# Kernel tuning notes

Hardware: AMD Instinct MI355X
Metric: run time of the kernel (lower is better)

The kernel has to match this reference:

```python
"""Four-layer conditioned hybrid decoder trunk (YOCO-style dual path).

Layers 0..N_A-1 (self-decoder): macaron half SwiGLU -> MoBA block-sparse attention -> macaron half SwiGLU.
After the last MoBA layer one shared, conditioned K/V set for all dilated branches is projected from the
residual stream. Layers N_A..DEPTH-1 (cross-decoder): macaron half SwiGLU -> LongNet-style dilated
sliding-window attention reading the shared K/V (own queries per layer) -> macaron half SwiGLU.
Every sub-layer: RMSNorm + adaLN shift/scale from c, gated residual add. Final RMSNorm.

Inputs:  x (BATCH, SEQ, D_MODEL) float32, c (BATCH, D_MODEL) float32, weights.
Output:  (BATCH, SEQ, D_MODEL).
"""
import jax, jax.numpy as jnp
from jax import lax

D_MODEL = 1024
BATCH = 8
SEQ = 2048
DEPTH = 4

HEAD_DIM = 64
N_HEADS = D_MODEL // HEAD_DIM
ATTN_DIM = N_HEADS * HEAD_DIM
D_FF = 256 * ((8 * D_MODEL // 3 + 255) // 256)
ROPE_THETA = 10000.0
RMS_EPS = 1e-6
N_A_LAYERS = DEPTH // 2
N_B_LAYERS = DEPTH - N_A_LAYERS
MOBA_BLOCK = 256
MOBA_TOPK = 3
MOBA_Q_CHUNK = 16
DILATED_BRANCHES = ((128, 1), (512, 4), (2048, 16))
N_BRANCHES = len(DILATED_BRANCHES)
N_SUBLAYERS = 3


def rms_norm(x, g):
    x32 = x.astype(jnp.float32)
    y = x32 * lax.rsqrt(jnp.mean(x32 * x32, axis=-1, keepdims=True) + RMS_EPS)
    return (y * g.astype(jnp.float32)).astype(x.dtype)


def modulate(h, shift, scale):
    return h * (1 + scale[:, None, :]) + shift[:, None, :]


def rope_tables(seq_len):
    inv = 1.0 / (ROPE_THETA ** (jnp.arange(0, HEAD_DIM, 2, dtype=jnp.float32) / HEAD_DIM))
    ang = jnp.arange(seq_len, dtype=jnp.float32)[:, None] * inv[None, :]
    return jnp.cos(ang), jnp.sin(ang)


def apply_rope(x, cos, sin):
    x32 = x.astype(jnp.float32)
    x1, x2 = jnp.split(x32, 2, axis=-1)
    c = cos[None, :, None, :]
    s = sin[None, :, None, :]
    return jnp.concatenate([x1 * c - x2 * s, x2 * c + x1 * s], axis=-1).astype(x.dtype)


def swiglu(h, w_gate, w_up, w_down):
    return (jax.nn.silu(h @ w_gate) * (h @ w_up)) @ w_down


def moba_attention(q, k, v):
    B, S, H, Dh = q.shape
    nb = -(-S // MOBA_BLOCK)
    Sp = nb * MOBA_BLOCK
    pad = ((0, 0), (0, Sp - S), (0, 0), (0, 0))
    q, k, v = jnp.pad(q, pad), jnp.pad(k, pad), jnp.pad(v, pad)
    scale = Dh ** -0.5
    kb = k.reshape(B, nb, MOBA_BLOCK, H, Dh)
    vb = v.reshape(B, nb, MOBA_BLOCK, H, Dh)
    k_mean = jnp.mean(kb.astype(jnp.float32), axis=2)
    gate = jnp.einsum('bshd,bnhd->bshn', q.astype(jnp.float32), k_mean)
    q_block = jnp.arange(Sp) // MOBA_BLOCK
    past = jnp.arange(nb)[None, :] < q_block[:, None]
    gate = jnp.where(past[None, :, None, :], gate, -jnp.inf)
    n_sel = min(MOBA_TOPK, max(nb - 1, 1))
    top_val, top_idx = lax.top_k(gate, n_sel)
    sel_valid = top_val > -jnp.inf
    kb_t = kb.transpose(0, 3, 1, 2, 4)
    vb_t = vb.transpose(0, 3, 1, 2, 4)
    n_chunks = Sp // MOBA_Q_CHUNK

    def to_chunks(t):
        return t.reshape(B, n_chunks, MOBA_Q_CHUNK, *t.shape[2:]).swapaxes(0, 1)

    b_ix = jnp.arange(B)[:, None, None, None]
    h_ix = jnp.arange(H)[None, None, :, None]
    in_blk = jnp.arange(MOBA_BLOCK)

    def chunk_fn(args):
        start, qc, idx, valid = args
        blk = start // MOBA_BLOCK
        k_own = lax.dynamic_slice_in_dim(k, blk * MOBA_BLOCK, MOBA_BLOCK, axis=1)
        v_own = lax.dynamic_slice_in_dim(v, blk * MOBA_BLOCK, MOBA_BLOCK, axis=1)
        q_pos = start + jnp.arange(MOBA_Q_CHUNK)
        k_pos = blk * MOBA_BLOCK + in_blk
        s_own = jnp.einsum('bqhd,bkhd->bqhk', qc, k_own).astype(jnp.float32) * scale
        causal = (k_pos[None, :] <= q_pos[:, None])[None, :, None, :]
        s_own = jnp.where(causal, s_own, -jnp.inf)
        k_sel = kb_t[b_ix, h_ix, idx]
        v_sel = vb_t[b_ix, h_ix, idx]
        s_sel = jnp.einsum('bqhd,bqhnkd->bqhnk', qc, k_sel).astype(jnp.float32) * scale
        s_sel = jnp.where(valid[..., None], s_sel, -jnp.inf)
        s_sel = s_sel.reshape(B, MOBA_Q_CHUNK, H, n_sel * MOBA_BLOCK)
        p = jax.nn.softmax(jnp.concatenate([s_own, s_sel], axis=-1), axis=-1).astype(v.dtype)
        p_own = p[..., :MOBA_BLOCK]
        p_sel = p[..., MOBA_BLOCK:].reshape(B, MOBA_Q_CHUNK, H, n_sel, MOBA_BLOCK)
        return (jnp.einsum('bqhk,bkhd->bqhd', p_own, v_own)
                + jnp.einsum('bqhnk,bqhnkd->bqhd', p_sel, v_sel))

    starts = jnp.arange(n_chunks, dtype=jnp.int32) * MOBA_Q_CHUNK
    out = lax.map(chunk_fn, (starts, to_chunks(q), to_chunks(top_idx), to_chunks(sel_valid)))
    out = out.swapaxes(0, 1).reshape(B, Sp, H, Dh)
    return out[:, :S]


def moba_mixer(h, w_qkv, w_o, cos, sin):
    B, S, _ = h.shape
    qkv = (h @ w_qkv).reshape(B, S, 3, N_HEADS, HEAD_DIM)
    q = apply_rope(qkv[:, :, 0], cos, sin)
    k = apply_rope(qkv[:, :, 1], cos, sin)
    v = qkv[:, :, 2]
    return moba_attention(q, k, v).reshape(B, S, ATTN_DIM) @ w_o


def to_strided(x, d):
    B, S = x.shape[:2]
    return x.reshape(B, S // d, d, *x.shape[2:]).swapaxes(1, 2).reshape(B * d, S // d, *x.shape[2:])


def from_strided(x, d, B):
    L = x.shape[1]
    return x.reshape(B, d, L, *x.shape[2:]).swapaxes(1, 2).reshape(B, L * d, *x.shape[2:])


def band_kv(t, n_dist):
    N, L = t.shape[:2]
    nb = -(-L // n_dist)
    tp = jnp.pad(t, ((0, 0), (n_dist, nb * n_dist - L), (0, 0), (0, 0)))
    tb = tp.reshape(N, nb + 1, n_dist, *t.shape[2:])
    return jnp.concatenate([tb[:, :-1], tb[:, 1:]], axis=2)


def band_attention(q, k_band, v_band, n_dist):
    N, L, H, Dh = q.shape
    nb = k_band.shape[1]
    qb = jnp.pad(q, ((0, 0), (0, nb * n_dist - L), (0, 0), (0, 0))).reshape(N, nb, n_dist, H, Dh)
    s = jnp.einsum('nbqhd,nbkhd->nbhqk', qb, k_band).astype(jnp.float32) * (Dh ** -0.5)
    a = jnp.arange(n_dist)[:, None]
    j = jnp.arange(2 * n_dist)[None, :]
    blk = jnp.arange(nb)[:, None, None]
    allowed = (j >= a) & (j <= a + n_dist) & (blk * n_dist + j >= n_dist)
    s = jnp.where(allowed[None, :, None], s, -jnp.inf)
    m = jnp.max(s, axis=-1, keepdims=True)
    p = jnp.exp(s - m)
    l = jnp.sum(p, axis=-1, keepdims=True)
    o = jnp.einsum('nbhqk,nbkhd->nbqhd', (p / l).astype(v_band.dtype), v_band)
    lse = (m + jnp.log(l))[..., 0]
    o = o.reshape(N, nb * n_dist, H, Dh)[:, :L]
    lse = lse.transpose(0, 1, 3, 2).reshape(N, nb * n_dist, H)[:, :L]
    return o, lse


def shared_kv_bands(h, w_kv, cos, sin):
    B, S, _ = h.shape
    kv = (h @ w_kv).reshape(B, S, N_BRANCHES, 2, N_HEADS, HEAD_DIM)
    bands = []
    for g, (window, dil) in enumerate(DILATED_BRANCHES):
        n_dist = window // dil
        k = apply_rope(kv[:, :, g, 0], cos, sin)
        v = kv[:, :, g, 1]
        bands.append((band_kv(to_strided(k, dil), n_dist), band_kv(to_strided(v, dil), n_dist)))
    return bands


def dilated_mixer(h, w_q, w_o, kv_bands, cos, sin):
    B, S, _ = h.shape
    q = apply_rope((h @ w_q).reshape(B, S, N_BRANCHES * N_HEADS, HEAD_DIM), cos, sin)
    q = q.reshape(B, S, N_BRANCHES, N_HEADS, HEAD_DIM)
    outs, lses = [], []
    for g, (window, dil) in enumerate(DILATED_BRANCHES):
        k_band, v_band = kv_bands[g]
        o, lse = band_attention(to_strided(q[:, :, g], dil), k_band, v_band, window // dil)
        outs.append(from_strided(o, dil, B))
        lses.append(from_strided(lse, dil, B))
    w = jax.nn.softmax(jnp.stack(lses, axis=0), axis=0).astype(h.dtype)
    o = jnp.einsum('gbsh,gbshd->bshd', w, jnp.stack(outs, axis=0))
    return o.reshape(B, S, ATTN_DIM) @ w_o


def setup_inputs(seed: int = 0) -> dict:
    key = jax.random.key(seed)
    ks = jax.random.split(key, 17)
    D, F = D_MODEL, D_FF

    def w(k, shape, fan_in, gain=1.0):
        return jax.random.normal(k, shape, jnp.float32) * (gain * fan_in ** -0.5)

    def norm_gain(k, shape):
        return 1.0 + 0.05 * jax.random.normal(k, shape, jnp.float32)

    return {
        "x": jax.random.normal(ks[0], (BATCH, SEQ, D), jnp.float32),
        "c": jax.random.normal(ks[1], (BATCH, D), jnp.float32),
        "ada_w": w(ks[2], (DEPTH, D, N_SUBLAYERS * 3 * D), D, 0.5),
        "ada_b": 0.02 * jax.random.normal(ks[3], (DEPTH, N_SUBLAYERS * 3 * D), jnp.float32),
        "norm_g": norm_gain(ks[4], (DEPTH, N_SUBLAYERS, D)),
        "ffn_w_gate": w(ks[5], (DEPTH, 2, D, F), D),
        "ffn_w_up": w(ks[6], (DEPTH, 2, D, F), D),
        "ffn_w_down": w(ks[7], (DEPTH, 2, F, D), F),
        "moba_w_qkv": w(ks[8], (N_A_LAYERS, D, 3 * ATTN_DIM), D),
        "moba_w_o": w(ks[9], (N_A_LAYERS, ATTN_DIM, D), ATTN_DIM),
        "kv_ada_w": w(ks[10], (D, 2 * D), D, 0.5),
        "kv_ada_b": 0.02 * jax.random.normal(ks[11], (2 * D,), jnp.float32),
        "kv_norm_g": norm_gain(ks[12], (D,)),
        "kv_w": w(ks[13], (D, N_BRANCHES * 2 * ATTN_DIM), D),
        "dil_w_q": w(ks[14], (N_B_LAYERS, D, N_BRANCHES * ATTN_DIM), D),
        "dil_w_o": w(ks[15], (N_B_LAYERS, ATTN_DIM, D), ATTN_DIM),
        "final_g": norm_gain(ks[16], (D,)),
    }


def reference(x, c, ada_w, ada_b, norm_g, ffn_w_gate, ffn_w_up, ffn_w_down,
              moba_w_qkv, moba_w_o, kv_ada_w, kv_ada_b, kv_norm_g, kv_w,
              dil_w_q, dil_w_o, final_g):
    B, S, D = x.shape
    cos, sin = rope_tables(S)
    c_act = jax.nn.silu(c)
    kv_bands = None
    for layer in range(DEPTH):
        if layer == N_A_LAYERS:
            kv_mod = (c_act @ kv_ada_w + kv_ada_b).reshape(B, 2, D)
            h_kv = modulate(rms_norm(x, kv_norm_g), kv_mod[:, 0], kv_mod[:, 1])
            kv_bands = shared_kv_bands(h_kv, kv_w, cos, sin)
        mod = (c_act @ ada_w[layer] + ada_b[layer]).reshape(B, N_SUBLAYERS, 3, D)
        h = modulate(rms_norm(x, norm_g[layer, 0]), mod[:, 0, 0], mod[:, 0, 1])
        x = x + 0.5 * mod[:, 0, 2][:, None, :] * swiglu(h, ffn_w_gate[layer, 0], ffn_w_up[layer, 0], ffn_w_down[layer, 0])
        h = modulate(rms_norm(x, norm_g[layer, 1]), mod[:, 1, 0], mod[:, 1, 1])
        if layer < N_A_LAYERS:
            y = moba_mixer(h, moba_w_qkv[layer], moba_w_o[layer], cos, sin)
        else:
            lb = layer - N_A_LAYERS
            y = dilated_mixer(h, dil_w_q[lb], dil_w_o[lb], kv_bands, cos, sin)
        x = x + mod[:, 1, 2][:, None, :] * y
        h = modulate(rms_norm(x, norm_g[layer, 2]), mod[:, 2, 0], mod[:, 2, 1])
        x = x + 0.5 * mod[:, 2, 2][:, None, :] * swiglu(h, ffn_w_gate[layer, 1], ffn_w_up[layer, 1], ffn_w_down[layer, 1])
    return rms_norm(x, final_g)
```

## Files before the change

### kernel.hip

```cpp
#include <hip/hip_runtime.h>
#include <hip/hip_cooperative_groups.h>
#include <cstdio>
#include <cstdint>
namespace cg = cooperative_groups;
namespace pg8 {
#define PG8_LAS __attribute__((address_space(3)))
typedef unsigned short bf16_t;
typedef short bf16x8 __attribute__((ext_vector_type(8)));
typedef float f32x4 __attribute__((ext_vector_type(4)));
typedef unsigned u32x4 __attribute__((ext_vector_type(4)));
constexpr int BM = 256, BK = 64, HALF = 128, HTB = HALF * BK * 2  , STAGE_BYTES = 8 * HTB, NXCD = 8, WGM = 8;

__host__ __device__ __forceinline__ int lds_byte(int r, int c) { const int st = (r >> 4) * 2 + (c >> 5), rr = r & 15, cc = c & 31, ob = rr * 64 + cc * 2; return st * 1024 + (ob ^ (((ob >> 9) & 1) << 5)); }
__host__ __device__ __forceinline__ void stage_rc(int b, int& R, int& C) { const int st = b / 1024, sb = b % 1024, swz = sb ^ (((sb >> 9) & 1) << 5); R = (st >> 1) * 16 + swz / 64; C = (st & 1) * 32 + (swz % 64) / 2; }
__host__ __device__ __forceinline__ int perm32(int rho) { const int n = rho >> 4, i = rho & 15; return 8 * (i >> 2) + 4 * n + (i & 3); }

struct Unit { int pm, pn; };
struct Gemm { const bf16_t* A; const bf16_t* Bt; int M, N, K; };
struct StaticOrder {
    int nM, nN, nwg, G, c;
    __host__ __device__ void init(int M, int N, int G_, int c_) { nM = M / BM; nN = N / BM; nwg = nM * nN; G = G_; c = c_; }
    __host__ __device__ bool next(int i, Unit& u) const {
        const long L = (long)i * G + c; if (L >= nwg) return false;
        int wgid = (int)L; { const int q = nwg / NXCD, r = nwg % NXCD, xcd = wgid % NXCD, off = wgid / NXCD; wgid = (xcd < r ? xcd * (q + 1) : r * (q + 1) + (xcd - r) * q) + off; }
// ... 2 lines not shown
    }
    __device__ __forceinline__ void a_ready(const Unit&) const {}
    __device__ __forceinline__ void done(const Unit&) const {}
};
__device__ __forceinline__ unsigned cvt_pk_bf16(float lo, float hi) { unsigned r; asm volatile("v_cvt_pk_bf16_f32 %0, %1, %2" : "=v"(r) : "v"(lo), "v"(hi)); return r; }
typedef unsigned u32x2 __attribute__((ext_vector_type(2)));

struct EpiSwiglu {
    static constexpr bool PERM = true, AFTER_DRAIN = false;
    bf16_t* O; int ldo;
    __device__ __forceinline__ void operator()(const f32x4 (&acc)[2][2][4][2], const Unit& u, int wr, int wc, int fr, int fq) const {
        const int row0 = u.pm * BM + wr * 64 + fr;
        const int f0 = (u.pn * BM + wc * 32 + 8 * fq) >> 1;
#pragma unroll
        for (int ai = 0; ai < 2; ++ai)
#pragma unroll
            for (int m = 0; m < 4; ++m) { bf16_t* rowp = O + (size_t)(row0 + ai * HALF + m * 16) * ldo + f0;
#pragma unroll
                for (int bj = 0; bj < 2; ++bj) { const f32x4 g = acc[ai][bj][m][0], up = acc[ai][bj][m][1]; float v[4];
#pragma unroll
                    for (int j = 0; j < 4; ++j) { const float e = __builtin_amdgcn_exp2f(g[j] * -1.4426950408889634f); v[j] = g[j] * __builtin_amdgcn_rcpf(1.f + e) * up[j]; }
                    u32x2 w; w.x = cvt_pk_bf16(v[0], v[1]); w.y = cvt_pk_bf16(v[2], v[3]);
                    *(u32x2*)(rowp + bj * (HALF / 2)) = w; }
                asm volatile("" ::: "memory"); }
    }
};

struct EpiResid {
    static constexpr bool PERM = true, AFTER_DRAIN = false;
    const float* xin; float* xout; const float* gate; int ldg; float coef;
    __device__ __forceinline__ void operator()(const f32x4 (&acc)[2][2][4][2], const Unit& u, int wr, int wc, int fr, int fq) const {
        const int row0 = u.pm * BM + wr * 64 + fr, c0 = u.pn * BM + wc * 32 + 8 * fq;
        const float* gp = gate + (size_t)(u.pm >> 3) * ldg + c0;
        f32x4 gv[2][2];
#pragma unroll
        for (int bj = 0; bj < 2; ++bj)
#pragma unroll
            for (int n = 0; n < 2; ++n) gv[bj][n] = *(const f32x4*)(gp + bj * HALF + 4 * n) * coef;
#pragma unroll
        for (int ai = 0; ai < 2; ++ai)
#pragma unroll
            for (int m = 0; m < 4; ++m) { const size_t off = (size_t)(row0 + ai * HALF + m * 16) * 1024 + c0;
#pragma unroll
                for (int bj = 0; bj < 2; ++bj)
#pragma unroll
                    for (int n = 0; n < 2; ++n) { const f32x4 xi = *(const f32x4*)(xin + off + bj * HALF + 4 * n);
                        *(f32x4*)(xout + off + bj * HALF + 4 * n) = xi + gv[bj][n] * acc[ai][bj][m][n]; }
                asm volatile("" ::: "memory"); }
    }
};

struct EpiRope {
    static constexpr bool PERM = true, AFTER_DRAIN = false;
    bf16_t* O; int ldo; const float* cs; unsigned rope_mask; int kgrp; float* kpart;
    __device__ __forceinline__ void operator()(const f32x4 (&acc)[2][2][4][2], const Unit& u, int wr, int wc, int fr, int fq) const {
        const int row0 = u.pm * BM + wr * 64 + fr, colt = u.pn * BM, c0 = colt + wc * 32 + 8 * fq;
        const int grp = colt >> 10; const bool rope = (rope_mask >> grp) & 1u; const bool ksum = (grp == kgrp);
        const int dlo = 16 * (wc & 1) + 4 * fq;
        f32x4 ks[2][2];
#pragma unroll
        for (int bj = 0; bj < 2; ++bj) { ks[bj][0] = (f32x4){0.f, 0.f, 0.f, 0.f}; ks[bj][1] = (f32x4){0.f, 0.f, 0.f, 0.f}; }
        f32x4 cov[2][4], siv[2][4];
#pragma unroll
        for (int ai = 0; ai < 2; ++ai)
#pragma unroll
            for (int m = 0; m < 4; ++m) { const int pos = (row0 + ai * HALF + m * 16) & 2047;
                cov[ai][m] = (f32x4){1.f, 1.f, 1.f, 1.f}; siv[ai][m] = (f32x4){0.f, 0.f, 0.f, 0.f};
                if (rope) { cov[ai][m] = *(const f32x4*)(cs + pos * 32 + dlo); siv[ai][m] = *(const f32x4*)(cs + 65536 + pos * 32 + dlo); } }
#pragma unroll
        for (int ai = 0; ai < 2; ++ai)
#pragma unroll
            for (int m = 0; m < 4; ++m) { const int row = row0 + ai * HALF + m * 16;
                const f32x4 co = cov[ai][m], si = siv[ai][m];
                bf16_t* rowp = O + (size_t)row * ldo + c0;
#pragma unroll
                for (int bj = 0; bj < 2; ++bj) { const f32x4 x1 = acc[ai][bj][m][0], x2 = acc[ai][bj][m][1];
                    const f32x4 lo = x1 * co - x2 * si, hi = x2 * co + x1 * si;
                    ks[bj][0] += lo; ks[bj][1] += hi;
                    u32x4 w; w.x = cvt_pk_bf16(lo[0], lo[1]); w.y = cvt_pk_bf16(lo[2], lo[3]); w.z = cvt_pk_bf16(hi[0], hi[1]); w.w = cvt_pk_bf16(hi[2], hi[3]);
                    *(u32x4*)(rowp + bj * HALF) = w; }
                asm volatile("" ::: "memory"); }
        if (ksum) {
#pragma unroll
            for (int bj = 0; bj < 2; ++bj)
#pragma unroll
                for (int n = 0; n < 2; ++n)
#pragma unroll
                    for (int j = 0; j < 4; ++j) { float v = ks[bj][n][j]; v += __shfl_xor(v, 1); v += __shfl_xor(v, 2); v += __shfl_xor(v, 4); v += __shfl_xor(v, 8); ks[bj][n][j] = v; }
            if (fr == 0) { float* kp = kpart + ((size_t)u.pm * 2 + wr) * 1024 + (c0 & 1023);
#pragma unroll
                for (int bj = 0; bj < 2; ++bj)
#pragma unroll
                    for (int n = 0; n < 2; ++n) *(f32x4*)(kp + bj * HALF + 4 * n) = ks[bj][n]; }
        }
    }
};
template <class Epi, class Sched, bool ALIGN_EPI = false, bool SP2 = false>
__device__ __forceinline__ void gemm_phase(PG8_LAS unsigned char* lds, const Gemm g, const Sched& S, const Epi& E) {
    int tid_ = threadIdx.x; asm volatile("" : "+v"(tid_));
    const int tid = tid_, wid = __builtin_amdgcn_readfirstlane(tid >> 6), lane = tid & 63, wr = wid >> 2, wc = wid & 3, fr = lane & 15, fq = lane >> 4;
    const int K = g.K, nt = K / BK;
    unsigned voffA[2], voffB[2];
#pragma unroll
    for (int i = 0; i < 2; ++i) { int R, C; stage_rc(tid * 16 + i * 8192, R, C); const int Rb = Epi::PERM ? ((R & ~31) + perm32(R & 31)) : R;
        voffA[i] = (unsigned)(R * K + C) * 2u; voffB[i] = (unsigned)(Rb * K + C) * 2u; }
    const size_t kstep = (size_t)(BK * 2);
    const size_t hstep = (size_t)HALF * K * 2;
    const size_t tstep = 2 * hstep;
    const unsigned ldsw = (unsigned)wid * 1024u;
    const int aoff = lds_byte(wr * 64 + fr, fq * 8), boff = lds_byte(wc * 32 + fr, fq * 8);
#define PG8_SA(b, h) (((b) * 2 + (h)) * HTB)
#define PG8_SB(b, h) ((4 + (b) * 2 + (h)) * HTB)
#define PG8_STAGE(bufoff, gbase, voff) do { _Pragma("unroll") for (int _i = 0; _i < 2; ++_i) \
        __builtin_amdgcn_global_load_lds((const unsigned*)((const char*)(gbase) + (voff)[_i]), (PG8_LAS unsigned*)(lds + (bufoff) + ldsw + _i * 8192), 16, 0, 0); } while (0)
#define PG8_LDA(dst, b, h) do { _Pragma("unroll") for (int m = 0; m < 4; ++m) _Pragma("unroll") for (int k = 0; k < 2; ++k) dst[m][k] = *(const PG8_LAS bf16x8*)(lds + PG8_SA(b, h) + aoff + m * 2048 + k * 1024); } while (0)
#define PG8_LDB(dst, b, h) do { _Pragma("unroll") for (int n = 0; n < 2; ++n) _Pragma("unroll") for (int k = 0; k < 2; ++k) dst[n][k] = *(const PG8_LAS bf16x8*)(lds + PG8_SB(b, h) + boff + n * 2048 + k * 1024); } while (0)
#define PG8_MMA(ai, bj, At, Bt) do { __builtin_amdgcn_s_setprio(1); _Pragma("unroll") for (int m = 0; m < 4; ++m) _Pragma("unroll") for (int n = 0; n < 2; ++n) _Pragma("unroll") for (int k = 0; k < 2; ++k) \
        acc[ai][bj][m][n] = __builtin_amdgcn_mfma_f32_16x16x32_bf16(Bt[n][k], At[m][k], acc[ai][bj][m][n], 0, 0, 0); __builtin_amdgcn_s_setprio(0); } while (0)
#define PG8_WAIT_V(n) asm volatile("s_waitcnt vmcnt(" #n ")" ::: "memory")
#define PG8_WAIT_L(n) asm volatile("s_waitcnt lgkmcnt(" #n ")" ::: "memory")
#define PG8_BAR __builtin_amdgcn_s_barrier()
#define PG8_SCHED __builtin_amdgcn_sched_barrier(0)
    Unit cur, nxt; int ui = 0;
    if (!S.next(0, cur)) return;
    f32x4 acc[2][2][4][2];
#pragma unroll
    for (int a = 0; a < 2; ++a)
#pragma unroll
        for (int b = 0; b < 2; ++b)
#pragma unroll
            for (int m = 0; m < 4; ++m)
#pragma unroll
                for (int n = 0; n < 2; ++n) acc[a][b][m][n] = (f32x4){0.f, 0.f, 0.f, 0.f};
// ... 143 lines not shown
            if (MODE == 1 || MODE == 2) { const bool ok = (MODE == 1) ? (kap <= a) : (kap >= a); v = ok ? v : -INFINITY; s[h2][r] = v; }
            mx = fmaxf(mx, v); }
    if (MODE == 3) mx = rowok ? mx : -INFINITY;
    mx = fmaxf(mx, __shfl_xor(mx, 32));
    const float mn = fmaxf(m, mx);
    if (__any((mn > m) ? 1 : 0)) {
        const float ms = (mn == -INFINITY) ? 0.f : mn;
        const float alpha = __builtin_amdgcn_exp2f((m - ms) * C2);
        l *= alpha;
#pragma unroll
        for (int r = 0; r < 16; ++r) { o[0][r] *= alpha; o[1][r] *= alpha; }
        m = mn;
    }
    float mc = ((m == -INFINITY) ? 0.f : m) * C2;
    if (MODE == 3) mc = rowok ? mc : INFINITY;
    float ps = 0.f;
#pragma unroll
    for (int h2 = 0; h2 < NS; ++h2)
#pragma unroll
        for (int r = 0; r < 16; ++r) { const float p = __builtin_amdgcn_exp2f(__builtin_fmaf(s[h2][r], C2, -mc)); s[h2][r] = p; ps += p; }
    l += ps;
    bf16x8 pb[NS][2];
#pragma unroll
    for (int h2 = 0; h2 < NS; ++h2)
#pragma unroll
        for (int st = 0; st < 2; ++st) { v4u w; w.x = cvtpk(s[h2][8 * st], s[h2][8 * st + 1]); w.y = cvtpk(s[h2][8 * st + 2], s[h2][8 * st + 3]); w.z = cvtpk(s[h2][8 * st + 4], s[h2][8 * st + 5]); w.w = cvtpk(s[h2][8 * st + 6], s[h2][8 * st + 7]);
            pb[h2][st] = __builtin_bit_cast(bf16x8, w); }
    LAS const char* vb = Vt + (4 * hi + ((lane & 15) >> 2)) * KP + (16 * ((lane >> 4) & 1) + 4 * (lane & 3)) * 2;
#pragma unroll
    for (int h2 = 0; h2 < NS; ++h2)
#pragma unroll
        for (int st = 0; st < 2; ++st)
#pragma unroll
            for (int d0 = 0; d0 < 2; ++d0) { const s16x4 lo = vtr(vb + (32 * h2 + 16 * st) * KP + 64 * d0), hh = vtr(vb + (32 * h2 + 16 * st + 8) * KP + 64 * d0);
                const bf16x8 vf = (bf16x8){lo[0], lo[1], lo[2], lo[3], hh[0], hh[1], hh[2], hh[3]};
                o[d0] = __builtin_amdgcn_mfma_f32_32x32x16_bf16(vf, pb[h2][st], o[d0], 0, 0, 0); }
}

#ifndef PROBE_STREAM
#define PROBE_STREAM 0
#endif
#ifndef PROBE_MCOMP
#define PROBE_MCOMP 0
#endif
#ifndef PROBE_DCOMP
#define PROBE_DCOMP 0
#endif
__device__ __forceinline__ void moba_unit(int b, int h, int qb, const bf16* __restrict__ QKV, const float* __restrict__ kpart, bf16* __restrict__ O, LAS char* lds) {
    int tid_ = threadIdx.x; asm volatile("" : "+v"(tid_));
    const int tid = tid_, lane = tid & 63, wid = __builtin_amdgcn_readfirstlane(tid >> 6), r32 = lane & 31, hi = lane >> 5;
    LAS char* Kb = lds; LAS char* Vb = lds + 2 * TILEB; LAS float* km = (LAS float*)(lds + 4 * TILEB);
    const size_t rowb = (size_t)b * SEQ;
    const int skey = tid >> 3, sch = tid & 7, soff = skey * KP + sch * 16;
    const bf16* kg = QKV + (rowb + skey) * 3072 + 1024 + h * 64 + sch * 8;
    const int T = 4 + 4 * qb;
    { const size_t o0 = (size_t)(qb * 256) * 3072; const v4u kv = *(const v4u*)(kg + o0), vv = *(const v4u*)(kg + o0 + 1024);
      *(LAS v4u*)(Kb + soff) = kv; *(LAS v4u*)(Vb + soff) = vv; }
    if (qb > 0) { const int n = tid >> 6, d = tid & 63; if (n < qb) { const float* kp = kpart + ((size_t)(b * 8 + n) * 2) * 1024 + h * 64 + d; km[n * 64 + d] = (kp[0] + kp[1024]) * (1.f / 256.f); } }
    bf16x8 qf[4];
    { const bf16* qp = QKV + (rowb + qb * 256 + wid * 32 + r32) * 3072 + h * 64 + 8 * hi;
#pragma unroll
      for (int d0 = 0; d0 < 4; ++d0) qf[d0] = *(const bf16x8*)(qp + 16 * d0); }
    __syncthreads();
    unsigned sel = 0u;
    if (qb > 0) {
        float g[7];
#pragma unroll
        for (int n = 0; n < 7; ++n) { float a = -INFINITY;
            if (n < qb) { a = 0.f;
#pragma unroll
                for (int d0 = 0; d0 < 4; ++d0)
#pragma unroll
                    for (int e = 0; e < 8; ++e) a += bf2f(qf[d0][e]) * km[n * 64 + 16 * d0 + 8 * hi + e];
                a += __shfl_xor(a, 32); }
            g[n] = a; }
#pragma unroll
        for (int n = 0; n < 7; ++n) if (n < qb) { int rank = 0;
#pragma unroll
            for (int n2 = 0; n2 < 7; ++n2) if (n2 != n) rank += (g[n2] > g[n] || (g[n2] == g[n] && n2 < n)) ? 1 : 0;
            if (rank < 3) sel |= (1u << n); }
    }
    float m = -INFINITY, l = 0.f; f32x16 o[2];
#pragma unroll
    for (int r = 0; r < 16; ++r) { o[0][r] = 0.f; o[1][r] = 0.f; }
#if PROBE_MCOMP
    float md = -INFINITY, ld = 0.f; f32x16 od[2];
    for (int r = 0; r < 16; ++r) { od[0][r] = 0.f; od[1][r] = 0.f; }
#endif
    v4u kvA, vvA;
    { const int nt = 1; const int krow = (nt < 4) ? qb * 256 + 64 * nt : 64 * (nt - 4); const size_t o1 = (size_t)krow * 3072; kvA = *(const v4u*)(kg + o1); vvA = *(const v4u*)(kg + o1 + 1024); }
    for (int it = 0; it < T; ++it) {
        const int cur = it & 1; const bool more = (it + 1 < T);
        v4u kvB, vvB;
        { const int nt = (it + 2 < T) ? it + 2 : T - 1; const int krow = (nt < 4) ? qb * 256 + 64 * nt : 64 * (nt - 4); const size_t o1 = (size_t)krow * 3072; kvB = *(const v4u*)(kg + o1); vvB = *(const v4u*)(kg + o1 + 1024); }
        LAS const char* Kt = Kb + cur * TILEB; LAS const char* Vt = Vb + cur * TILEB;
        if (it < 4) {
            if (64 * it <= 32 * wid + 31) {
                if (64 * it + 63 <= 32 * wid) att_tile<0, false>(Kt, Vt, qf, m, l, o, lane, 0, true);
                else att_tile<1, false>(Kt, Vt, qf, m, l, o, lane, 32 * wid + r32 - 64 * it, true); }
        } else {
            const int n = (it - 4) >> 2; const bool ok = (sel >> n) & 1u;
            if (__any(ok ? 1 : 0)) att_tile<3, false>(Kt, Vt, qf, m, l, o, lane, 0, ok);
        }
#if PROBE_MCOMP
        if (it >= 4) { const int n = (it - 4) >> 2; const bool ok = (sel >> n) & 1u;
            if (__any(ok ? 1 : 0)) att_tile<3, false>(Kt, Vt, qf, md, ld, od, lane, 0, ok); }
        else if (64 * it <= 32 * wid + 31) att_tile<1, false>(Kt, Vt, qf, md, ld, od, lane, 32 * wid + r32 - 64 * it, true);
#endif
        if (more) { *(LAS v4u*)(Kb + (cur ^ 1) * TILEB + soff) = kvA; *(LAS v4u*)(Vb + (cur ^ 1) * TILEB + soff) = vvA; }
        kvA = kvB; vvA = vvB;
        __syncthreads();
    }
#if PROBE_MCOMP
    if (ld == 12345.678f) { o[0] += od[0]; o[1] += od[1]; l += md; }
#endif
    l += __shfl_xor(l, 32); const float inv = 1.f / l;
    bf16* op = O + (rowb + qb * 256 + wid * 32 + r32) * 1024 + h * 64 + 4 * hi;
#pragma unroll
    for (int d0 = 0; d0 < 2; ++d0)
#pragma unroll
        for (int rq = 0; rq < 4; ++rq) { v2u w; w.x = cvtpk(o[d0][4 * rq] * inv, o[d0][4 * rq + 1] * inv); w.y = cvtpk(o[d0][4 * rq + 2] * inv, o[d0][4 * rq + 3] * inv);
            *(v2u*)(op + 32 * d0 + 8 * rq) = w; }
}

constexpr int DSLOTS = 384;
__device__ __forceinline__ void dil_geom(int U, int wid, int r32, int& g, int& h, int& res, int& qi0, int& slot0, size_t& rowq) {
    g = U >> 10; const int rem = U & 1023, b = (rem >> 4) & 7, rv = rem >> 7, lg = 2 * g; h = rem & 15;
    if (g < 2) { res = (g == 0) ? 0 : (rv >> 1); qi0 = ((g == 0) ? 256 * rv : 256 * (rv & 1)) + 32 * wid; slot0 = 32 * wid; }
    else { const int hb = wid >> 2; res = 2 * rv + hb; qi0 = 32 * (wid & 3); slot0 = qi0 - 128 + 128 * hb; }
    rowq = (size_t)b * SEQ + res + ((size_t)(qi0 + r32) << lg);
}
__device__ __forceinline__ void dil_issue_q(int U, const bf16* __restrict__ Q3, int wid, int r32, int hi, bf16x8 (&qn)[4]) {
    int g, h, res, qi0, slot0; size_t rowq; dil_geom(U, wid, r32, g, h, res, qi0, slot0, rowq);
    const bf16* qp = Q3 + rowq * 3072 + g * 1024 + h * 64 + 8 * hi;
#pragma unroll
    for (int d0 = 0; d0 < 4; ++d0) qn[d0] = *(const bf16x8*)(qp + 16 * d0);
}
__device__ __forceinline__ void dil_issue(int U, const bf16* __restrict__ KV, int tid, v4u (&kk)[6], v4u (&vv)[6]) {
    const int g = U >> 10, rem = U & 1023, h = rem & 15, b = (rem >> 4) & 7, rv = rem >> 7, lg = 2 * g, ch = tid & 7;
    const bf16* base = KV + (size_t)b * SEQ * 6144 + g * 2048 + h * 64 + ch * 8;
    const int r = (g == 0) ? 0 : (rv >> 1), i0 = (g == 0) ? 256 * rv : 256 * (rv & 1);
#pragma unroll
    for (int p = 0; p < 6; ++p) { const int slot = p * 64 + (tid >> 3); int t;
        if (g < 2) { int j = i0 - 128 + slot; j = (j < 0) ? 0 : j; t = r + (j << lg); }
        else { t = 2 * rv + ((slot >> 7) & 1) + 16 * (slot & 127); }
        const bf16* src = base + (size_t)t * 6144; kk[p] = *(const v4u*)src; vv[p] = *(const v4u*)(src + 1024); }
}
__device__ __forceinline__ void dil_phase(int G, const bf16* __restrict__ Q3, const bf16* __restrict__ KV, bf16* __restrict__ og0, bf16* __restrict__ og1, bf16* __restrict__ og2, float* __restrict__ lse, LAS char* lds) {
    int tid_ = threadIdx.x; asm volatile("" : "+v"(tid_));
    const int tid = tid_, lane = tid & 63, wid = __builtin_amdgcn_readfirstlane(tid >> 6), r32 = lane & 31, hi = lane >> 5;
    LAS char* Kr = lds; LAS char* Vr = lds + DSLOTS * KP;
    v4u kk[6], vv[6]; bf16x8 qn[4];
    int U = blockIdx.x;
    if (U < 3072) { dil_issue(U, KV, tid, kk, vv); dil_issue_q(U, Q3, wid, r32, hi, qn); }
    for (; U < 3072; U += G) {
        int g, h, res, qi0, slot0; size_t rowq; dil_geom(U, wid, r32, g, h, res, qi0, slot0, rowq);
        bf16x8 qf[4];
#pragma unroll
        for (int d0 = 0; d0 < 4; ++d0) qf[d0] = qn[d0];
#pragma unroll
        for (int p = 0; p < 6; ++p) { const int so = (p * 64 + (tid >> 3)) * KP + (tid & 7) * 16; *(LAS v4u*)(Kr + so) = kk[p]; *(LAS v4u*)(Vr + so) = vv[p]; }
        __syncthreads();
        if (U + G < 3072) { dil_issue(U + G, KV, tid, kk, vv); dil_issue_q(U + G, Q3, wid, r32, hi, qn); }
        float m = -INFINITY, l = 0.f; f32x16 o[2];
#pragma unroll
        for (int rr = 0; rr < 16; ++rr) { o[0][rr] = 0.f; o[1][rr] = 0.f; }
        { LAS const char* Kw = Kr + slot0 * KP; LAS const char* Vw = Vr + slot0 * KP;
          if (qi0 >= 128) att_tile<2, false>(Kw, Vw, qf, m, l, o, lane, r32, true);
          else if (qi0 >= 96) att_tile<0, true>(Kw + 32 * KP, Vw + 32 * KP, qf, m, l, o, lane, 0, true);
          if (qi0 >= 64) att_tile<0, false>(Kw + 64 * KP, Vw + 64 * KP, qf, m, l, o, lane, 0, true);
          else if (qi0 >= 32) att_tile<0, true>(Kw + 96 * KP, Vw + 96 * KP, qf, m, l, o, lane, 0, true);
          att_tile<1, true>(Kw + 128 * KP, Vw + 128 * KP, qf, m, l, o, lane, r32, true); }
#if PROBE_DCOMP
        { float md = -INFINITY, ld = 0.f; f32x16 od[2];
          for (int r = 0; r < 16; ++r) { od[0][r] = 0.f; od[1][r] = 0.f; }
          LAS const char* Kw = Kr + slot0 * KP; LAS const char* Vw = Vr + slot0 * KP;
          if (qi0 >= 128) att_tile<2, false>(Kw, Vw, qf, md, ld, od, lane, r32, true);
          else if (qi0 >= 96) att_tile<0, true>(Kw + 32 * KP, Vw + 32 * KP, qf, md, ld, od, lane, 0, true);
          if (qi0 >= 64) att_tile<0, false>(Kw + 64 * KP, Vw + 64 * KP, qf, md, ld, od, lane, 0, true);
          else if (qi0 >= 32) att_tile<0, true>(Kw + 96 * KP, Vw + 96 * KP, qf, md, ld, od, lane, 0, true);
          att_tile<1, true>(Kw + 128 * KP, Vw + 128 * KP, qf, md, ld, od, lane, r32, true);
          if (ld == 12345.678f) { o[0] += od[0]; o[1] += od[1]; l += md; } }
#endif
        l += __shfl_xor(l, 32); const float inv = 1.f / l;
        bf16* ogp = (g == 0) ? og0 : (g == 1) ? og1 : og2;
        bf16* op = ogp + rowq * 1024 + h * 64 + 4 * hi;
#pragma unroll
        for (int d0 = 0; d0 < 2; ++d0)
#pragma unroll
            for (int rq = 0; rq < 4; ++rq) { v2u w; w.x = cvtpk(o[d0][4 * rq] * inv, o[d0][4 * rq + 1] * inv); w.y = cvtpk(o[d0][4 * rq + 2] * inv, o[d0][4 * rq + 3] * inv);
                *(v2u*)(op + 32 * d0 + 8 * rq) = w; }
        if (hi == 0) lse[((size_t)g * M + rowq) * 16 + h] = m * C2 + __builtin_amdgcn_logf(l);
        __syncthreads();
    }
}

#define XB_TMO      128
#define XB_XCNT(j)  (256  + 64 * (j))
#define XB_XSUB(j)  (1280 + 64 * (j))
// ... 351 lines not shown
    }
}

__global__ void __launch_bounds__(NWAVES * 64, 2) yoco_fwd(Args A) {
    extern __shared__ __attribute__((aligned(16))) unsigned char lds_raw[];
    LAS unsigned char* lds = (LAS unsigned char*)lds_raw;
    cg::grid_group grid = cg::this_grid();
    const int G = gridDim.x, NGW = G * NWAVES;
    volatile LAS unsigned* barst = (volatile LAS unsigned*)(lds + LDS_BARST);
    if (threadIdx.x < 2) barst[threadIdx.x] = 0u;
    __syncthreads();
    unsigned* barw = (unsigned*)(A.ws + WS_BAR);
    XcdBarrier bar; bar.bar = barw; bar.x = 0u; bar.st = barst;

    for (int step = A.ph_lo; step < A.ph_hi; ++step) {
        int type, sl; decode_vstep(step, type, sl);
        if (step == A.ph_lo && blockIdx.x == 0 && A.ph_hi > A.ph_lo + 1) for (int i = threadIdx.x; i < PCNT_OFF + 12 * 64; i += NWAVES * 64) barw[i] = 0u;
        int tid_ = threadIdx.x; asm volatile("" : "+v"(tid_));
        const int tid = tid_, lane = tid & 63, wave = __builtin_amdgcn_readfirstlane(tid >> 6), gw = blockIdx.x * NWAVES + wave;
        kargp_t ap = (kargp_t)__builtin_amdgcn_kernarg_segment_ptr(); asm volatile("" : "+s"(ap));
        unsigned char* ws = ap->ws;
        float* MOD = (float*)(ws + WS_MOD); float* KVMOD = (float*)(ws + WS_KVMOD); const float* CS = (const float*)(ws + WS_ROPE);
        float* KPART = (float*)(ws + WS_KPART); float* LSE = (float*)(ws + WS_LSE);
        bf16* H = (bf16*)(ws + WS_H); bf16* KVB = (bf16*)(ws + WS_KV);
        bf16* SCR0 = (bf16*)(ws + WS_SCR); bf16* SCR96 = (bf16*)(ws + WS_SCR + 96 * MiB); bf16* SCR128 = (bf16*)(ws + WS_SCR + 128 * MiB);
        float* X = ap->out;
        const int l = sl / 3, s = sl % 3;
        const float* modl = MOD + (size_t)l * NB * 9216 + s * 3072;
        switch (type) {
        case T_PRO: {
#if PROBE_STREAM
            {
                float accp = 0.f; const int gt = blockIdx.x * (NWAVES * 64) + tid, NT = G * NWAVES * 64;
                for (int t = 0; t < 4; ++t) { const f32x4* p = (const f32x4*)(t == 0 ? ap->in[I_ADAW] : t == 1 ? ap->in[I_WG] : t == 2 ? ap->in[I_WU] : ap->in[I_WDN]);
                    const int n4 = (t == 0) ? (4 * 1024 * 9216 / 4) : (8 * 1024 * 2816 / 4);
                    for (int i = gt; i + 7 * NT < n4; i += 8 * NT) { f32x4 v[8];
#pragma unroll
                        for (int q = 0; q < 8; ++q) v[q] = __builtin_nontemporal_load(p + i + q * NT);
#pragma unroll
                        for (int q = 0; q < 8; ++q) accp += v[q].x + v[q].y + v[q].z + v[q].w; } }
                if (accp == 12345.678f) ((float*)(ws + WS_LSE))[gt] = accp; }
#endif
            Args L;
#pragma unroll
            for (int i = 0; i < 17; ++i) L.in[i] = ap->in[i];
            L.out = ap->out; L.ws = ap->ws; L.ph_lo = 0; L.ph_hi = 0; prologue(L, lds, G); } break;
        case T_NORM: norm_rows(ap, ws, 0, ap->in[I_X], gw, NGW, M / NGW, lane); break;
        case T_GKV: case T_GQ: {
            const bf16* Ain = H; const bf16* Wt; bf16* Op = SCR0; int N = 3072, kgrp = -1; unsigned rmask = 0x7u;
            if (type == T_GKV) { Ain = SCR96; Wt = (const bf16*)(ws + WS_WKV); Op = KVB; N = 6144; rmask = 0x15u; }
            else if (l < 2) { Wt = (const bf16*)(ws + WS_WQKV + (size_t)l * 3072 * D * 2); rmask = 0x3u; kgrp = 1; }
            else { Wt = (const bf16*)(ws + WS_WDQ + (size_t)(l - 2) * 3072 * D * 2); }
            pg8::Gemm g{Ain, Wt, M, N, D}; pg8::StaticOrder S; S.init(M, N, G, (int)blockIdx.x);
            pg8::EpiRope E{Op, N, CS, rmask, kgrp, KPART};
            pg8::gemm_phase<pg8::EpiRope, pg8::StaticOrder, true, true>(lds, g, S, E);
        } break;
        case T_GUP: {
            const int ls = l * 2 + (s >> 1);
            pg8::Gemm g{H, (const bf16*)(ws + WS_WGU + ls * SZ_WGU), M, 2 * FF, D}; pg8::StaticOrder S; S.init(M, 2 * FF, G, (int)blockIdx.x);
            pg8::EpiSwiglu E{SCR0, FF};
            pg8::gemm_phase<pg8::EpiSwiglu, pg8::StaticOrder, true, true>(lds, g, S, E);
        } break;
        case T_GDOWN: case T_GWO: {
            const bf16* Ain; const bf16* Wt; int K; float coef; const float* xin = X;
            if (type == T_GDOWN) { const int ls = l * 2 + (s >> 1); Ain = SCR0; Wt = (const bf16*)(ws + WS_WD + ls * SZ_WD); K = FF; coef = 0.5f; if (sl == 0) xin = ap->in[I_X]; }
            else { Ain = (l < 2) ? SCR96 : SCR0; Wt = (l < 2) ? (const bf16*)(ws + WS_WOM + (size_t)l * D * D * 2) : (const bf16*)(ws + WS_WDO + (size_t)(l - 2) * D * D * 2); K = D; coef = 1.0f; }
            pg8::Gemm g{Ain, Wt, M, D, K}; pg8::StaticOrder S; S.init(M, D, G, (int)blockIdx.x);
            pg8::EpiResidNorm E; E.sl = sl;
            pg8::gemm_phase<pg8::EpiResidNorm, pg8::StaticOrder, false, true>(lds, g, S, E);
        } break;
        case T_ATT: case T_ATTD: {
            if (l < 2) {
                for (int u = blockIdx.x; u < 1024; u += G) { const int c = u & 255, i = u >> 8, bh = c >> 1, p = c & 1;
                    const int qb = p ? ((i == 0) ? 5 : (i == 1) ? 2 : (i == 2) ? 4 : 3) : ((i == 0) ? 7 : (i == 1) ? 0 : (i == 2) ? 6 : 1);
                    moba_unit(bh >> 4, bh & 15, qb, SCR0, KPART, SCR96, (LAS char*)lds); }
            } else {
                dil_phase(G, SCR0, KVB, H, SCR96, SCR128, LSE, (LAS char*)lds);
            }
        } break;
        case T_COMB: {
            const bf16* o0 = H; const bf16* o1 = SCR96; const bf16* o2 = SCR128;
            const int NT = G * NWAVES * 64;
            for (int idx0 = blockIdx.x * (NWAVES * 64) + tid; idx0 < M * 128; idx0 += 4 * NT) {
                float lv[4][3]; bf16x8 av[4][3];
#pragma unroll
                for (int q = 0; q < 4; ++q) { const int idx = idx0 + q * NT, row = idx >> 7, c8 = idx & 127, h = c8 >> 3; const size_t off = (size_t)row * D + c8 * 8;
                    lv[q][0] = LSE[((size_t)0 * M + row) * 16 + h]; lv[q][1] = LSE[((size_t)1 * M + row) * 16 + h]; lv[q][2] = LSE[((size_t)2 * M + row) * 16 + h];
                    av[q][0] = *(const bf16x8*)(o0 + off); av[q][1] = *(const bf16x8*)(o1 + off); av[q][2] = *(const bf16x8*)(o2 + off); }
#pragma unroll
                for (int q = 0; q < 4; ++q) { const int idx = idx0 + q * NT, row = idx >> 7, c8 = idx & 127; const size_t off = (size_t)row * D + c8 * 8;
                    const float mx = fmaxf(lv[q][0], fmaxf(lv[q][1], lv[q][2])); float w0 = __builtin_amdgcn_exp2f(lv[q][0] - mx), w1 = __builtin_amdgcn_exp2f(lv[q][1] - mx), w2 = __builtin_amdgcn_exp2f(lv[q][2] - mx);
                    const float inv = 1.f / (w0 + w1 + w2); w0 *= inv; w1 *= inv; w2 *= inv;
                    float r[8];
#pragma unroll
                    for (int e = 0; e < 8; ++e) r[e] = w0 * bf2f(av[q][0][e]) + w1 * bf2f(av[q][1][e]) + w2 * bf2f(av[q][2][e]);
                    v4u w; w.x = cvtpk(r[0], r[1]); w.y = cvtpk(r[2], r[3]); w.z = cvtpk(r[4], r[5]); w.w = cvtpk(r[6], r[7]);
                    *(v4u*)(SCR0 + off) = w; } }
        } break;
        default: break;
        }
        if (step + 1 < A.ph_hi) {
            if (step == A.ph_lo) { grid.sync(); bar = xcd_barrier_post(barw, barst); }
            else if (!(type == T_GQ && sl == 7)) { xcd_barrier(bar); if (PROBE_SYNC) xcd_barrier(bar); }
        }
    }
}

// ... 31 lines not shown
```

Baseline: 4.072 ms.

## Store Q/K/V head-major with dilation-permuted positions for contiguous attention loads

The rope GEMM epilogue now writes Q/K/V into a [group][batch][head][position][64] layout instead of row-major token rows. For the dilated branches, positions are permuted so that each residue class is contiguous. The MoBA and dilated attention loaders are rewritten to index this layout, so K/V gathers in the dilated path become contiguous 128-byte rows rather than strided 6144-element rows. The cost is scattered epilogue stores and more index arithmetic per row, with a risk of layout mismatches between producer and consumers.

```diff
diff --git a/kernel.hip b/kernel.hip
--- a/kernel.hip
+++ b/kernel.hip
@@ -78,7 +78,7 @@
 
 struct EpiRope {
     static constexpr bool PERM = true, AFTER_DRAIN = false;
-    bf16_t* O; int ldo; const float* cs; unsigned rope_mask; int kgrp; float* kpart;
+    bf16_t* O; int ldo; const float* cs; unsigned rope_mask; int kgrp; float* kpart; int lmode;
     __device__ __forceinline__ void operator()(const f32x4 (&acc)[2][2][4][2], const Unit& u, int wr, int wc, int fr, int fq) const {
         const int row0 = u.pm * BM + wr * 64 + fr, colt = u.pn * BM, c0 = colt + wc * 32 + 8 * fq;
         const int grp = colt >> 10; const bool rope = (rope_mask >> grp) & 1u; const bool ksum = (grp == kgrp);
@@ -98,13 +98,16 @@
 #pragma unroll
             for (int m = 0; m < 4; ++m) { const int row = row0 + ai * HALF + m * 16;
                 const f32x4 co = cov[ai][m], si = siv[ai][m];
-                bf16_t* rowp = O + (size_t)row * ldo + c0;
+                const int lg = (lmode == 0) ? 0 : (lmode == 1) ? 2 * grp : 2 * (grp >> 1);
+                const int s_ = row & 2047, p_ = ((s_ & ((1 << lg) - 1)) << (11 - lg)) | (s_ >> lg);
+                const int hc = (c0 & 1023) >> 6;
+                bf16_t* rowp = O + ((((size_t)(grp * 8 + (u.pm >> 3)) * 16 + hc) * 2048 + p_) * 64 + (c0 & 63));
 #pragma unroll
                 for (int bj = 0; bj < 2; ++bj) { const f32x4 x1 = acc[ai][bj][m][0], x2 = acc[ai][bj][m][1];
                     const f32x4 lo = x1 * co - x2 * si, hi = x2 * co + x1 * si;
                     ks[bj][0] += lo; ks[bj][1] += hi;
                     u32x4 w; w.x = cvt_pk_bf16(lo[0], lo[1]); w.y = cvt_pk_bf16(lo[2], lo[3]); w.z = cvt_pk_bf16(hi[0], hi[1]); w.w = cvt_pk_bf16(hi[2], hi[3]);
-                    *(u32x4*)(rowp + bj * HALF) = w; }
+                    *(u32x4*)(rowp + (size_t)bj * 2 * 2048 * 64) = w; }
                 asm volatile("" ::: "memory"); }
         if (ksum) {
 #pragma unroll
@@ -354,13 +357,14 @@
     LAS char* Kb = lds; LAS char* Vb = lds + 2 * TILEB; LAS float* km = (LAS float*)(lds + 4 * TILEB);
     const size_t rowb = (size_t)b * SEQ;
     const int skey = tid >> 3, sch = tid & 7, soff = skey * KP + sch * 16;
-    const bf16* kg = QKV + (rowb + skey) * 3072 + 1024 + h * 64 + sch * 8;
+    const size_t HSZ = (size_t)SEQ * 64, GSZ = (size_t)NB * 16 * HSZ;
+    const bf16* kg = QKV + GSZ + ((size_t)(b * 16 + h)) * HSZ + (size_t)skey * 64 + sch * 8;
     const int T = 4 + 4 * qb;
-    { const size_t o0 = (size_t)(qb * 256) * 3072; const v4u kv = *(const v4u*)(kg + o0), vv = *(const v4u*)(kg + o0 + 1024);
+    { const size_t o0 = (size_t)(qb * 256) * 64; const v4u kv = *(const v4u*)(kg + o0), vv = *(const v4u*)(kg + o0 + GSZ);
       *(LAS v4u*)(Kb + soff) = kv; *(LAS v4u*)(Vb + soff) = vv; }
     if (qb > 0) { const int n = tid >> 6, d = tid & 63; if (n < qb) { const float* kp = kpart + ((size_t)(b * 8 + n) * 2) * 1024 + h * 64 + d; km[n * 64 + d] = (kp[0] + kp[1024]) * (1.f / 256.f); } }
     bf16x8 qf[4];
-    { const bf16* qp = QKV + (rowb + qb * 256 + wid * 32 + r32) * 3072 + h * 64 + 8 * hi;
+    { const bf16* qp = QKV + ((size_t)(b * 16 + h)) * HSZ + (size_t)(qb * 256 + wid * 32 + r32) * 64 + 8 * hi;
 #pragma unroll
       for (int d0 = 0; d0 < 4; ++d0) qf[d0] = *(const bf16x8*)(qp + 16 * d0); }
     __syncthreads();
@@ -390,11 +394,11 @@
     for (int r = 0; r < 16; ++r) { od[0][r] = 0.f; od[1][r] = 0.f; }
 #endif
     v4u kvA, vvA;
-    { const int nt = 1; const int krow = (nt < 4) ? qb * 256 + 64 * nt : 64 * (nt - 4); const size_t o1 = (size_t)krow * 3072; kvA = *(const v4u*)(kg + o1); vvA = *(const v4u*)(kg + o1 + 1024); }
+    { const int nt = 1; const int krow = (nt < 4) ? qb * 256 + 64 * nt : 64 * (nt - 4); const size_t o1 = (size_t)krow * 64; kvA = *(const v4u*)(kg + o1); vvA = *(const v4u*)(kg + o1 + GSZ); }
     for (int it = 0; it < T; ++it) {
         const int cur = it & 1; const bool more = (it + 1 < T);
         v4u kvB, vvB;
-        { const int nt = (it + 2 < T) ? it + 2 : T - 1; const int krow = (nt < 4) ? qb * 256 + 64 * nt : 64 * (nt - 4); const size_t o1 = (size_t)krow * 3072; kvB = *(const v4u*)(kg + o1); vvB = *(const v4u*)(kg + o1 + 1024); }
+        { const int nt = (it + 2 < T) ? it + 2 : T - 1; const int krow = (nt < 4) ? qb * 256 + 64 * nt : 64 * (nt - 4); const size_t o1 = (size_t)krow * 64; kvB = *(const v4u*)(kg + o1); vvB = *(const v4u*)(kg + o1 + GSZ); }
         LAS const char* Kt = Kb + cur * TILEB; LAS const char* Vt = Vb + cur * TILEB;
         if (it < 4) {
             if (64 * it <= 32 * wid + 31) {
@@ -434,19 +438,21 @@
 }
 __device__ __forceinline__ void dil_issue_q(int U, const bf16* __restrict__ Q3, int wid, int r32, int hi, bf16x8 (&qn)[4]) {
     int g, h, res, qi0, slot0; size_t rowq; dil_geom(U, wid, r32, g, h, res, qi0, slot0, rowq);
-    const bf16* qp = Q3 + rowq * 3072 + g * 1024 + h * 64 + 8 * hi;
+    const int b_ = (int)(rowq >> 11), lg_ = 2 * g;
+    const bf16* qp = Q3 + (((size_t)(g * 8 + b_) * 16 + h) * 2048 + ((size_t)res << (11 - lg_)) + (qi0 + r32)) * 64 + 8 * hi;
 #pragma unroll
     for (int d0 = 0; d0 < 4; ++d0) qn[d0] = *(const bf16x8*)(qp + 16 * d0);
 }
 __device__ __forceinline__ void dil_issue(int U, const bf16* __restrict__ KV, int tid, v4u (&kk)[6], v4u (&vv)[6]) {
     const int g = U >> 10, rem = U & 1023, h = rem & 15, b = (rem >> 4) & 7, rv = rem >> 7, lg = 2 * g, ch = tid & 7;
-    const bf16* base = KV + (size_t)b * SEQ * 6144 + g * 2048 + h * 64 + ch * 8;
+    const size_t HSZ = (size_t)SEQ * 64, GSZ = (size_t)NB * 16 * HSZ;
+    const bf16* base = KV + (size_t)(2 * g) * GSZ + ((size_t)(b * 16 + h)) * HSZ + ch * 8;
     const int r = (g == 0) ? 0 : (rv >> 1), i0 = (g == 0) ? 256 * rv : 256 * (rv & 1);
 #pragma unroll
-    for (int p = 0; p < 6; ++p) { const int slot = p * 64 + (tid >> 3); int t;
-        if (g < 2) { int j = i0 - 128 + slot; j = (j < 0) ? 0 : j; t = r + (j << lg); }
-        else { t = 2 * rv + ((slot >> 7) & 1) + 16 * (slot & 127); }
-        const bf16* src = base + (size_t)t * 6144; kk[p] = *(const v4u*)src; vv[p] = *(const v4u*)(src + 1024); }
+    for (int p = 0; p < 6; ++p) { const int slot = p * 64 + (tid >> 3); int pos;
+        if (g < 2) { int j = i0 - 128 + slot; j = (j < 0) ? 0 : j; pos = (r << (11 - lg)) + j; }
+        else { pos = (2 * rv) * 128 + (slot & 255); }
+        const bf16* src = base + (size_t)pos * 64; kk[p] = *(const v4u*)src; vv[p] = *(const v4u*)(src + GSZ); }
 }
 __device__ __forceinline__ void dil_phase(int G, const bf16* __restrict__ Q3, const bf16* __restrict__ KV, bf16* __restrict__ og0, bf16* __restrict__ og1, bf16* __restrict__ og2, float* __restrict__ lse, LAS char* lds) {
     int tid_ = threadIdx.x; asm volatile("" : "+v"(tid_));
@@ -904,7 +910,7 @@
             else if (l < 2) { Wt = (const bf16*)(ws + WS_WQKV + (size_t)l * 3072 * D * 2); rmask = 0x3u; kgrp = 1; }
             else { Wt = (const bf16*)(ws + WS_WDQ + (size_t)(l - 2) * 3072 * D * 2); }
             pg8::Gemm g{Ain, Wt, M, N, D}; pg8::StaticOrder S; S.init(M, N, G, (int)blockIdx.x);
-            pg8::EpiRope E{Op, N, CS, rmask, kgrp, KPART};
+            pg8::EpiRope E{Op, N, CS, rmask, kgrp, KPART, (type == T_GKV) ? 2 : (l < 2) ? 0 : 1};
             pg8::gemm_phase<pg8::EpiRope, pg8::StaticOrder, true, true>(lds, g, S, E);
         } break;
         case T_GUP: {
```

Result: no change. 4.028 ms (-1.1%).
